# Performance work log

Measured on AMD Instinct MI355X. Metric: run time of the kernel, lower is better.

Reference implementation:

```python
import jax
import jax.numpy as jnp
from jax import lax

D_MODEL = 1024
BATCH = 16
SEQ = 256
DEPTH = 2
DEC_BATCH = 2
DEC_SEQ = 2048
PAST_LEN = 256

GRID_W = 64
HEAD_DIM = 64
NA_HEADS = 6
NA_WIN_ROWS = 8
NA_WIN_COLS = 16
ML_HEADS = 4
ML_CHUNK = 64
GQA_HEADS = 6
GQA_KV_HEADS = 2
Q_BLOCK = 128
ROPE_THETA = 10000.0
N_EXPERTS = 16
EC_CAPACITY = 2
EXPERT_HIDDEN = 2816
NORM_EPS = 1e-6
NA_W = NA_HEADS * HEAD_DIM
ML_W = ML_HEADS * HEAD_DIM
GQA_W = GQA_HEADS * HEAD_DIM
GQA_KV_W = GQA_KV_HEADS * HEAD_DIM
MIX_W = NA_W + ML_W + GQA_W
N_GATES = 4 * ML_HEADS
PROJ_SIZES = (NA_W, NA_W, NA_W, ML_W, ML_W, ML_W, ML_W, N_GATES, GQA_W, GQA_KV_W, GQA_KV_W)
PROJ_W = 3 * NA_W + 4 * ML_W + N_GATES + GQA_W + 2 * GQA_KV_W
DEEPNORM_ALPHA = (2 * DEPTH) ** 0.25
DEEPNORM_BETA = (8 * DEPTH) ** -0.25
ATTN_SCALE = HEAD_DIM ** -0.5
F32 = jnp.float32


def layer_norm(x, g, b):
    xf = x.astype(F32)
    mu = jnp.mean(xf, -1, keepdims=True)
    var = jnp.mean(jnp.square(xf - mu), -1, keepdims=True)
    return ((xf - mu) * lax.rsqrt(var + NORM_EPS) * g + b).astype(x.dtype)


def rms_norm(x, g):
    xf = x.astype(F32)
    return (xf * lax.rsqrt(jnp.mean(xf * xf, -1, keepdims=True) + NORM_EPS) * g).astype(x.dtype)


def adaln_modulation(cond, ada_w, ada_b):
    m = jax.nn.silu(cond) @ ada_w + ada_b
    return jnp.split(m, 6, axis=-1)


def modulate(x, shift, scale):
    return x * (1.0 + scale[:, None, :]) + shift[:, None, :]


def heads(a):
    return a.reshape(*a.shape[:-1], a.shape[-1] // HEAD_DIM, HEAD_DIM)


def split_projection(z):
    parts, start = [], 0
    for size in PROJ_SIZES:
        parts.append(z[..., start:start + size])
        start += size
    return parts


def axial_rope(n_tokens):
    t = jnp.arange(n_tokens)
    row = (t // GRID_W).astype(F32)
    col = (t % GRID_W).astype(F32)
    half = HEAD_DIM // 2
    inv = ROPE_THETA ** (-jnp.arange(0, half, 2, dtype=F32) / half)
    ang_r = row[:, None] * inv
    ang_c = col[:, None] * inv
    ang = jnp.concatenate([ang_r, ang_r, ang_c, ang_c], -1)
    return jnp.cos(ang), jnp.sin(ang)


def rotate_half(x):
    x1, x2 = jnp.split(x, 2, -1)
    return jnp.concatenate([-x2, x1], -1)


def apply_axial_rope(x, cos, sin):
    xf = x.astype(F32)
    xr, xc = jnp.split(xf, 2, -1)
    rot = jnp.concatenate([rotate_half(xr), rotate_half(xc)], -1)
    return (xf * cos[:, None, :] + rot * sin[:, None, :]).astype(x.dtype)


def dense_attention(q, k, v):
    B, S, Hq, d = q.shape
    Hk = k.shape[2]
    qg = q.reshape(B, S, Hk, Hq // Hk, d)
    s = jnp.einsum('bqhgd,bkhd->bhgqk', qg, k).astype(F32) * ATTN_SCALE
    p = jax.nn.softmax(s, -1).astype(v.dtype)
    o = jnp.einsum('bhgqk,bkhd->bqhgd', p, v)
    return o.reshape(B, S, Hq * d)


def neighbourhood_attention(q, k, v, rpb, ctx_k, ctx_v):
    B, L, H, d = q.shape
    rows = L // GRID_W
    kr = min(NA_WIN_ROWS, rows)
    kc = NA_WIN_COLS
    r = jnp.arange(rows)
    row_start = jnp.clip(r - kr // 2, 0, rows - kr)
    row_idx = row_start[:, None] + jnp.arange(kr)
    cq = jnp.arange(GRID_W)
    col_start = jnp.clip(cq - kc // 2, 0, GRID_W - kc)
    ck = jnp.arange(GRID_W)
    in_win = (ck[None, :] >= col_start[:, None]) & (ck[None, :] < col_start[:, None] + kc)
    dr = row_idx - r[:, None]
    dc = jnp.clip(ck[None, :] - cq[:, None], -(kc - 1), kc - 1)
    bias = rpb[:, dr[:, None, :, None] + NA_WIN_ROWS - 1, dc[None, :, None, :] + NA_WIN_COLS - 1]
    bias = jnp.transpose(bias, (1, 2, 0, 3, 4)).astype(F32)
    qg = q.reshape(B, rows, GRID_W, H, d)
    kg = k.reshape(B, rows, GRID_W, H, d)[:, row_idx]
    vg = v.reshape(B, rows, GRID_W, H, d)[:, row_idx]
    s_loc = jnp.einsum('brwhd,brjkhd->brwhjk', qg, kg).astype(F32) * ATTN_SCALE + bias[None]
    s_loc = jnp.where(in_win[None, None, :, None, None, :], s_loc, -jnp.inf)
    s_ctx = jnp.einsum('brwhd,bphd->brwhp', qg, ctx_k).astype(F32) * ATTN_SCALE
    n_loc = kr * GRID_W
    s = jnp.concatenate([s_loc.reshape(B, rows, GRID_W, H, n_loc), s_ctx], -1)
    p = jax.nn.softmax(s, -1).astype(v.dtype)
    p_loc = p[..., :n_loc].reshape(B, rows, GRID_W, H, kr, GRID_W)
    p_ctx = p[..., n_loc:]
    o = jnp.einsum('brwhjk,brjkhd->brwhd', p_loc, vg) + jnp.einsum('brwhp,bphd->brwhd', p_ctx, ctx_v)
    return o.reshape(B, L, H * d)


def gqa_latent(q, k, v, ctx_k, ctx_v):
    B, L, Hq, d = q.shape
    Hk = k.shape[2]
    keys = jnp.concatenate([ctx_k, k], 1)
    vals = jnp.concatenate([ctx_v, v], 1)
    qb = q.reshape(B, L // Q_BLOCK, Q_BLOCK, Hk, Hq // Hk, d).transpose(1, 0, 2, 3, 4, 5)

    def block(qi):
        s = jnp.einsum('bqhgd,bkhd->bhgqk', qi, keys).astype(F32) * ATTN_SCALE
        p = jax.nn.softmax(s, -1).astype(vals.dtype)
        return jnp.einsum('bhgqk,bkhd->bqhgd', p, vals)

    o = lax.map(block, qb)
    return o.transpose(1, 0, 2, 3, 4, 5).reshape(B, L, Hq * d)


def mlstm_chunked(q, k, v, log_i, log_f, c0, n0, m0):
    B, H, L, d = q.shape
    T = ML_CHUNK
    nc = L // T

    def to_chunks(a):
        return jnp.moveaxis(a.reshape(B, H, nc, T, *a.shape[3:]), 2, 0)

    xs = tuple(to_chunks(a) for a in (q, k, v, log_i, log_f))
    causal = jnp.tril(jnp.ones((T, T), bool))

    def step(carry, inp):
        c, n, m = carry
        qc, kc, vc, ic, fc = inp
        b = jnp.cumsum(fc, -1)
        dmat = b[..., :, None] - b[..., None, :] + ic[..., None, :]
        dmat = jnp.where(causal, dmat, -jnp.inf)
        m_inter = b + m[..., None]
        m_j = jnp.maximum(m_inter, jnp.max(dmat, -1))
        w = jnp.exp(dmat - m_j[..., None])
        decay = jnp.exp(m_inter - m_j)
        qk = jnp.einsum('bhjd,bhsd->bhjs', qc, kc) * w
        num = decay[..., None] * jnp.einsum('bhjk,bhkv->bhjv', qc, c) + jnp.einsum('bhjs,bhsv->bhjv', qk, vc)
        den = decay * jnp.einsum('bhjk,bhk->bhj', qc, n) + jnp.sum(qk, -1)
        h = num / jnp.maximum(jnp.abs(den), jnp.exp(-m_j))[..., None]
        b_last = b[..., -1]
        g = b_last[..., None] - b + ic
        m_new = jnp.maximum(b_last + m, jnp.max(g, -1))
        ws = jnp.exp(g - m_new[..., None])
        d_last = jnp.exp(b_last + m - m_new)
        c_new = d_last[..., None, None] * c + jnp.einsum('bhs,bhsk,bhsv->bhkv', ws, kc, vc)
        n_new = d_last[..., None] * n + jnp.einsum('bhs,bhsk->bhk', ws, kc)
        return (c_new, n_new, m_new), h

    (c, n, m), h = lax.scan(step, (c0, n0, m0), xs)
    h = jnp.moveaxis(h, 0, 2).reshape(B, H, L, d)
    return h, c, n, m


def mlstm_mix(ml, norm_g, c0, n0, m0):
    q, k, v, o, g = ml
    gi_f, gf_f, gi_b, gf_b = [jnp.swapaxes(a, 1, 2) for a in jnp.split(g.astype(F32), 4, -1)]
    c0, n0, m0 = c0.astype(F32), n0.astype(F32), m0.astype(F32)
    h_f, cf, nf, mf = mlstm_chunked(q, k, v, gi_f, jax.nn.log_sigmoid(gf_f), c0[:, 0], n0[:, 0], m0[:, 0])
    flip = lambda a: jnp.flip(a, 2)
    h_b, cb, nb, mb = mlstm_chunked(flip(q), flip(k), flip(v), flip(gi_b), jax.nn.log_sigmoid(flip(gf_b)),
                                    c0[:, 1], n0[:, 1], m0[:, 1])
    h = h_f + flip(h_b)
    mu = jnp.mean(h, -1, keepdims=True)
    var = jnp.mean(jnp.square(h - mu), -1, keepdims=True)
    h = (h - mu) * lax.rsqrt(var + NORM_EPS)
    B, H, L, d = h.shape
    h = jnp.swapaxes(h, 1, 2).reshape(B, L, H * d) * norm_g
    out = (h * jax.nn.sigmoid(o.astype(F32))).astype(o.dtype)
    return out, (jnp.stack([cf, cb], 1), jnp.stack([nf, nb], 1), jnp.stack([mf, mb], 1))


def mixer_inputs(h, w_in, b_gate, qk_norm_g):
    z = h @ w_in
    na_q, na_k, na_v, ml_q, ml_k, ml_v, ml_o, ml_g, gq_q, gq_k, gq_v = split_projection(z)
    to_bhld = lambda a: jnp.swapaxes(heads(a), 1, 2).astype(F32)
    na = (heads(na_q), heads(na_k), heads(na_v))
    ml = (to_bhld(ml_q), to_bhld(ml_k) * ATTN_SCALE, to_bhld(ml_v), ml_o, ml_g + b_gate)
    gq = (rms_norm(heads(gq_q), qk_norm_g[0]), rms_norm(heads(gq_k), qk_norm_g[1]), heads(gq_v))
    return na, ml, gq


def context_mixers(h, w_in, b_gate, qk_norm_g, ml_norm_g):
    na, ml, gq = mixer_inputs(h, w_in, b_gate, qk_norm_g)
    B = h.shape[0]
    zc = jnp.zeros((B, 2, ML_HEADS, HEAD_DIM, HEAD_DIM), F32)
    zn = jnp.zeros((B, 2, ML_HEADS, HEAD_DIM), F32)
    zm = jnp.zeros((B, 2, ML_HEADS), F32)
    out_a = dense_attention(*na)
    out_b, (sc, sn, sm) = mlstm_mix(ml, ml_norm_g, zc, zn, zm)
    out_c = dense_attention(*gq)
    mixed = jnp.concatenate([out_a, out_b, out_c], -1)
    return mixed, (na[1], na[2], gq[1], gq[2], sc, sn, sm)


def latent_mixers(h, w_in, b_gate, qk_norm_g, ml_norm_g, rpb, ck_a, cv_a, ck_c, cv_c, sc, sn, sm):
    na, ml, gq = mixer_inputs(h, w_in, b_gate, qk_norm_g)
    out_a = neighbourhood_attention(na[0], na[1], na[2], rpb, ck_a, cv_a)
    out_b, _ = mlstm_mix(ml, ml_norm_g, sc, sn, sm)
    cos, sin = axial_rope(h.shape[1])
    out_c = gqa_latent(apply_axial_rope(gq[0], cos, sin), apply_axial_rope(gq[1], cos, sin), gq[2], ck_c, cv_c)
    return jnp.concatenate([out_a, out_b, out_c], -1)


def expert_choice_ffn(x, router_w, w_gate, w_up, w_down):
    n = x.shape[0]
    cap = EC_CAPACITY * n // N_EXPERTS
    aff = jax.nn.softmax((x @ router_w).astype(F32), -1)
    g, idx = lax.top_k(aff.T, cap)
    xe = x[idx]
    hid = jax.nn.silu(jnp.einsum('ecd,edf->ecf', xe, w_gate)) * jnp.einsum('ecd,edf->ecf', xe, w_up)
# ... rest of the reference not shown
```

## Files before the change

### kernel.hip

```cpp
#ifndef EMU
#include <hip/hip_runtime.h>
#define DEV __device__ __forceinline__
#else
#define DEV static inline __attribute__((always_inline))
#endif
#include <stdint.h>
#include <stddef.h>

#ifndef CFG_D
#define CFG_D 1024
#define CFG_BATCH 16
#define CFG_SEQ 256
#define CFG_DEC_BATCH 2
#define CFG_DEC_SEQ 2048
#define CFG_PAST 256
#define CFG_EH 2816
#endif
constexpr int D = CFG_D, BATCH = CFG_BATCH, SEQ = CFG_SEQ, DEC_BATCH = CFG_DEC_BATCH, DEC_SEQ = CFG_DEC_SEQ, PAST = CFG_PAST, EH = CFG_EH;
constexpr int DEPTH = 2, HD = 64, NAH = 6, MLH = 4, GQH = 6, GQKV = 2, NEXP = 16, GRIDW = 64;
constexpr int NP = BATCH * SEQ, NS = DEC_BATCH * DEC_SEQ, NT = NP + NS, NCOND = 1 + DEC_BATCH;
constexpr int PROJ_W = 2832, MIXW = 1024;
constexpr int CAP_P = SEQ / 8, CAP_S = DEC_SEQ / 8, SLOTS = BATCH * CAP_P + DEC_BATCH * CAP_S;
constexpr int ROWS = DEC_SEQ / GRIDW, KR = ROWS < 8 ? ROWS : 8, KC = 16;
constexpr int NCH_P = SEQ / 64, NCH_S = DEC_SEQ / 64;
// ... 90 lines not shown
DEV float fexp(float x) {
#ifdef EMU
    return expf(x);
#else
    return __expf(x);
#endif
}
DEV float fexp2(float x) {
#ifdef EMU
    return exp2f(x);
#else
    return __builtin_amdgcn_exp2f(x);
#endif
}
DEV float frcp(float x) {
#ifdef EMU
    return 1.f / x;
#else
    return __builtin_amdgcn_rcpf(x);
#endif
}
DEV float sigmoidf_(float x) { return frcp(1.f + fexp(-x)); }
DEV float siluf_(float x) { return x * frcp(1.f + fexp(-x)); }
DEV float logsigmoidf_(float x) { return fminf(x, 0.f) - log1pf(expf(-fabsf(x))); }
DEV f16v mfma32(s8v a, s8v b, f16v c) {
#ifdef EMU
    return emu_mfma_32x32x16_bf16(a, b, c);
#else
    typedef __bf16 bf8 __attribute__((ext_vector_type(8)));
    return __builtin_amdgcn_mfma_f32_32x32x16_bf16(__builtin_bit_cast(bf8, a), __builtin_bit_cast(bf8, b), c, 0, 0, 0);
#endif
}
DEV s4v lds_tr16(const void* p) {
#ifdef EMU
    return emu_ds_read_tr16_b64(p);
#else
    typedef s4v __attribute__((address_space(3))) * lp;
    return __builtin_amdgcn_ds_read_tr16_b64_v4i16((lp)(p));
#endif
}
#ifdef EMU
DEV float wave_sum(float v) { for (int m = 32; m >= 1; m >>= 1) v += __shfl_xor(v, m); return v; }
#else
template <int CTRL, int RM> DEV float dpp_f(float v) { return __builtin_bit_cast(float, __builtin_amdgcn_update_dpp(0, __builtin_bit_cast(int, v), CTRL, RM, 0xF, false)); }
DEV float wave_sum(float v) {
    v += dpp_f<0xB1, 0xF>(v); v += dpp_f<0x4E, 0xF>(v); v += dpp_f<0x141, 0xF>(v); v += dpp_f<0x140, 0xF>(v);
    v += dpp_f<0x142, 0xA>(v); v += dpp_f<0x143, 0xC>(v);
// ... 246 lines not shown
        lstoreA(1, 1); lstoreB(1, b1);
        __syncthreads();
        gloadA((kt + 2) * 64, t2, 0);
        compute2(1, 0);
        lstoreA(0, 0);
        gloadA((kt + 2) * 64, t2, 1);
        gloadB((kt + 3) * 64, t2, b1);
        compute2(1, 2);
        lstoreA(0, 1); lstoreB(0, b0);
        __syncthreads();
    }
    }
    if (VAR & 32) { float t = 0.f; for (int i = 0; i < NTW; ++i) t += acc[i][0][0] + acc[i][1][5]; if (t == 123.456f) *(float*)smem = t; }
    else epi(acc);
}

DEV void phase_ada(const Params& p, char* smem) {
    const int tid = get_tid();
    float* siluS = (float*)smem;
    float* red = (float*)(smem + NCOND * D * 4);
    for (int i = tid; i < NCOND * D; i += 512) {
        const int cnd = i / D, k = i % D;
        const float c = cnd == 0 ? p.in[I_CCTX][k] : p.in[I_C][(cnd - 1) * D + k];
        siluS[i] = c / (1.f + expf(-c));
    }
    __syncthreads();
    constexpr int CPL = 6 * D / 32, NCHUNK = DEPTH * CPL, KG = D / 16;
    float* mods = (float*)(p.ws + WS_MODS);
    const int col = tid & 31, kg = tid >> 5;
    for (int u = blockIdx.x; u < NCHUNK; u += gridDim.x) {
        const int l = u / CPL, c0 = (u % CPL) * 32;
        const float* W = p.in[I_ADAW] + (size_t)l * D * 6 * D + c0 + col;
        float acc[NCOND];
#pragma unroll
        for (int c = 0; c < NCOND; ++c) acc[c] = 0.f;
#pragma unroll 8
        for (int k = kg * KG; k < kg * KG + KG; ++k) {
            const float w = W[(size_t)k * 6 * D];
#pragma unroll
            for (int c = 0; c < NCOND; ++c) acc[c] += siluS[c * D + k] * w;
        }
#pragma unroll
        for (int c = 0; c < NCOND; ++c) red[(kg * NCOND + c) * 32 + col] = acc[c];
        __syncthreads();
        if (tid < 32 * NCOND) {
            const int c = tid >> 5, cc = tid & 31;
            float s = 0.f;
            for (int g = 0; g < 16; ++g) s += red[(g * NCOND + c) * 32 + cc];
            mods[((size_t)l * NCOND + c) * 6 * D + c0 + cc] = s + p.in[I_ADAB][(size_t)l * 6 * D + c0 + cc];
        }
        __syncthreads();
    }
    const int gtid = blockIdx.x * 512 + tid, gsz = gridDim.x * 512;
    float* rope = (float*)(p.ws + WS_ROPE);
    for (int i = gtid; i < 64 * 16; i += gsz) {
        const int pos = i >> 4, fi = i & 15;
        const float inv = powf(10000.f, -(float)(2 * fi) / 32.f);
        const float ang = (float)pos * inv;
        rope[2 * i] = cosf(ang); rope[2 * i + 1] = sinf(ang);
    }
    constexpr int NNA = DEC_BATCH * DEPTH * PAST * NAH * HD, NGQ = DEC_BATCH * DEPTH * PAST * GQKV * HD;
    bf16_t* cnak = (bf16_t*)(p.ws + WS_CNAK); bf16_t* cnav = (bf16_t*)(p.ws + WS_CNAV);
    bf16_t* cgqk = (bf16_t*)(p.ws + WS_CGQK); bf16_t* cgqv = (bf16_t*)(p.ws + WS_CGQV);
    for (int i = gtid; i < NNA; i += gsz) { cnak[i] = f2bf(p.in[I_CNAK][i]); cnav[i] = f2bf(p.in[I_CNAV][i]); }
    for (int i = gtid; i < NGQ; i += gsz) { cgqk[i] = f2bf(p.in[I_CGQK][i]); cgqv[i] = f2bf(p.in[I_CGQV][i]); }
}

constexpr int EPL = D / 64;
constexpr int W16ROW = 20;
template <int MODE>
DEV void phase_rows(const Params& p, char* smem, int l) {
    const int tid = get_tid(), lane = tid & 63, wave = tid >> 6;
    float* W16 = (float*)smem;
    const bool need_w = (MODE == 1) || (l < DEPTH);
    if (need_w) {
        for (int i = tid; i < D * 4; i += 512) {
            const int k = i >> 2, q = i & 3;
            const float* src = (MODE == 1) ? p.in[I_RW] + ((size_t)l * D + k) * 16 + q * 4 : p.in[I_WIN] + ((size_t)l * D + k) * PROJ_W + 2176 + q * 4;
            *(f4v*)(W16 + k * W16ROW + q * 4) = *(const f4v*)src;
        }
    }
    __syncthreads();
// ... 21 lines not shown
#pragma unroll
                for (int j = 0; j < EPL; ++j) f[j] += bf2f(yr[lane + 64 * j]);
            }
#pragma unroll
            for (int j = 0; j < EPL; ++j) v[j] = ALPHA * xv[j] + gv[j] * f[j];
        } else {
            const float* u = (const float*)(p.ws + WS_U) + (size_t)t * D;
#pragma unroll
            for (int j = 0; j < EPL; ++j) v[j] = u[lane + 64 * j];
        }
        if (!(MODE == 0 && l == 0)) {
            const int li = (MODE == 0) ? (l - 1) * 2 + 1 : l * 2;
            const float* lg = p.in[I_LNG] + (size_t)li * D; const float* lb = p.in[I_LNB] + (size_t)li * D;
            float g[EPL], bb[EPL];
#pragma unroll
            for (int j = 0; j < EPL; ++j) { g[j] = lg[lane + 64 * j]; bb[j] = lb[lane + 64 * j]; }
            float s = 0.f;
#pragma unroll
            for (int j = 0; j < EPL; ++j) s += v[j];
            const float mu = wave_sum(s) * (1.f / D);
            float q = 0.f;
#pragma unroll
            for (int j = 0; j < EPL; ++j) { const float dlt = v[j] - mu; q += dlt * dlt; }
            const float rstd = 1.f / sqrtf(wave_sum(q) * (1.f / D) + EPS);
            float* dst = (MODE == 1) ? (float*)(p.ws + WS_X1) + (size_t)t * D
                       : (l == DEPTH) ? (t < NP ? p.out + O_YP + (size_t)t * D : p.out + O_YS + (size_t)(t - NP) * D) : (float*)(p.ws + WS_XBUF) + (size_t)t * D;
#pragma unroll
            for (int j = 0; j < EPL; ++j) { v[j] = (v[j] - mu) * rstd * g[j] + bb[j]; dst[lane + 64 * j] = v[j]; }
        }
        if (MODE == 1 || l < DEPTH) {
            const float* sh = mods + ((size_t)l * NCOND + cnd) * 6 * D + (MODE == 1 ? 3 * D : 0); const float* sc = sh + D;
            bf16_t* hb = (bf16_t*)(p.ws + (MODE == 1 ? WS_H2 : WS_HMOD)) + (size_t)t * D;
            {
                float s1[EPL], s0[EPL];
#pragma unroll
                for (int j = 0; j < EPL; ++j) { s1[j] = sc[lane + 64 * j]; s0[j] = sh[lane + 64 * j]; }
#pragma unroll
                for (int j = 0; j < EPL; ++j) { v[j] = v[j] * (1.f + s1[j]) + s0[j]; hb[lane + 64 * j] = f2bf(v[j]); }
            }
            CFENCE();
            float a16[16];
#pragma unroll
            for (int e = 0; e < 16; ++e) a16[e] = 0.f;
#pragma unroll
            for (int j = 0; j < EPL; ++j) {
                const float hv = v[j];
                const float* wr = W16 + (lane + 64 * j) * W16ROW;
#pragma unroll
                for (int q = 0; q < 4; ++q) { const f4v w4 = *(const f4v*)(wr + 4 * q); a16[4 * q] += hv * w4[0]; a16[4 * q + 1] += hv * w4[1]; a16[4 * q + 2] += hv * w4[2]; a16[4 * q + 3] += hv * w4[3]; }
                if (j & 1) CFENCE();
            }
            float mine = -1e30f;
#pragma unroll
            for (int e = 0; e < 16; ++e) { const float sm = wave_sum(a16[e]); if (lane == e) mine = sm; }
            if (MODE == 0) {
                if (lane < 16) ((float*)(p.ws + WS_GATES))[(size_t)t * 16 + lane] = mine + p.in[I_BGATE][l * 16 + lane];
            } else {
                float mx = mine;
                for (int m = 8; m >= 1; m >>= 1) mx = fmaxf(mx, __shfl_xor(mx, m));
                const float ex = lane < 16 ? expf(mine - mx) : 0.f;
                float sm = ex;
                for (int m = 8; m >= 1; m >>= 1) sm += __shfl_xor(sm, m);
                if (lane < 16) ((float*)(p.ws + WS_AFF))[(size_t)t * 16 + lane] = ex / sm;
            }
        }
    }
}

template <int NPL>
DEV void topk_wave(const Params& p, int tb, int cap, int sbase, int e, int lane) {
    const float* aff = (const float*)(p.ws + WS_AFF);
    int* idx = (int*)(p.ws + WS_IDX); float* gsel = (float*)(p.ws + WS_GSEL); int* tokslot = (int*)(p.ws + WS_TOKSLOT);
    unsigned bits[NPL];
#pragma unroll
    for (int i = 0; i < NPL; ++i) bits[i] = __builtin_bit_cast(unsigned, aff[(size_t)(tb + lane + 64 * i) * 16 + e]);
    unsigned T = 0u;
    for (int b = 30; b >= 0; --b) {
        const unsigned cand = T | (1u << b);
        int cnt = 0;
#pragma unroll
        for (int i = 0; i < NPL; ++i) cnt += __popcll(__ballot(bits[i] >= cand));
        if (cnt >= cap) T = cand;
    }
// ... 64 lines not shown
                if (seg >= 1 && isP) { f32out = 1; fbase = seg == 1 ? O_NAK : O_NAV; fhead = head; fheads = NAH; }
            } else if (cb < 2176) {
                const int seg = (cb - 1152) / 256, head = ((cb - 1152) % 256) / 64;
                dstb = (bf16_t*)(p.ws + (seg == 0 ? WS_MLQ : seg == 1 ? WS_MLK : seg == 2 ? WS_MLV : WS_MLO)) + (size_t)t0 * 256 + head * 64; dstride = 256;
                mode = seg == 1 ? 1 : 0;
            } else {
                const int c2 = cb - 2192;
                if (c2 < 384) { dstb = (bf16_t*)(p.ws + WS_GQQ) + (size_t)t0 * 384 + (c2 / 64) * 64; dstride = 384; mode = 2; }
                else if (c2 < 512) { const int head = (c2 - 384) / 64; dstb = (bf16_t*)(p.ws + WS_GQK) + (size_t)t0 * 128 + head * 64; dstride = 128; mode = 3;
                                     if (isP) { f32out = 1; fbase = O_GQK; fhead = head; fheads = GQKV; } }
                else { const int head = (c2 - 512) / 64; dstb = (bf16_t*)(p.ws + WS_GQV) + (size_t)t0 * 128 + head * 64; dstride = 128;
                       if (isP) { f32out = 1; fbase = O_GQV; fhead = head; fheads = GQKV; } }
            }
#pragma unroll
            for (int tt = 0; tt < 2; ++tt) {
                const int t = t0 + tt * 32 + l31;
                f16v v0 = acc[0][tt], v1 = acc[1][tt];
                if (mode == 1) { v0 *= ATT_SCALE; v1 *= ATT_SCALE; }
                if (mode >= 2) {
                    float ss = 0.f;
#pragma unroll
                    for (int r = 0; r < 16; ++r) ss += v0[r] * v0[r] + v1[r] * v1[r];
                    ss += __shfl_xor(ss, 32);
                    const float rn = 1.f / sqrtf(ss * (1.f / 64.f) + EPS);
                    const float* gq = p.in[I_QKG] + ((size_t)l * 2 + (mode == 2 ? 0 : 1)) * 64;
#pragma unroll
                    for (int r = 0; r < 16; ++r) {
                        const int d = (r & 3) + 8 * (r >> 2) + 4 * h;
                        v0[r] *= rn * gq[d]; v1[r] *= rn * gq[32 + d];
                    }
                }
                if (f32out) { const int bP = t / SEQ, sP = t % SEQ; store_head_f32(p.out + fbase + ((((size_t)bP * DEPTH + l) * SEQ + sP) * fheads + fhead) * 64, v0, v1, h); }
                if (mode >= 2 && !isP) {
                    const int pos = (t - NP) % DEC_SEQ, prow = pos / GRIDW, pcol = pos % GRIDW;
#pragma unroll
                    for (int rr = 0; rr < 8; ++rr) {
                        const int fi = (rr & 3) + 8 * ((rr >> 2) & 1) + 4 * h;
                        const float c0 = rope[(prow * 16 + fi) * 2], s0 = rope[(prow * 16 + fi) * 2 + 1];
                        const float c1 = rope[(pcol * 16 + fi) * 2], s1 = rope[(pcol * 16 + fi) * 2 + 1];
                        const float a_lo = v0[rr], a_hi = v0[rr + 8]; v0[rr] = a_lo * c0 - a_hi * s0; v0[rr + 8] = a_hi * c0 + a_lo * s0;
                        const float b_lo = v1[rr], b_hi = v1[rr + 8]; v1[rr] = b_lo * c1 - b_hi * s1; v1[rr + 8] = b_hi * c1 + b_lo * s1;
                    }
                }
                stage64_write_bf16(stg, tt, v0, v1, l31, h);
            }
            stage64_flush_bf16(stg, dstb, dstride, lane);
        });
// ... 33 lines not shown
                for (int i = 0; i < 8; ++i) {
                    const int r = (lane >> 3) + 8 * i, t = t0 + r;
                    const f4v a = *(const f4v*)(stg + r * LROW + (lane & 7) * 16);
                    const float* xr = (l == 0) ? (t < NP ? p.in[I_XP] + (size_t)t * D : p.in[I_XS] + (size_t)(t - NP) * D) : (const float*)(p.ws + WS_XBUF) + (size_t)t * D;
                    const f4v xv = *(const f4v*)(xr + f0);
                    f4v o;
#pragma unroll
                    for (int q = 0; q < 4; ++q) o[q] = ALPHA * xv[q] + gv[q] * a[q];
                    *(f4v*)(U + (size_t)t * D + f0) = o;
                }
                WAVE_SYNC();
            }
        });
    }
}

template <int VAR>
DEV void phase_gateup(const Params& p, char* smem, int l) {
    constexpr int NRB = SLOTS / 256, NCB = EH / 128, NU = NEXP * NCB * NRB;
    const int tid = get_tid(), lane = tid & 63, wave = tid >> 6, wm = wave & 3, wn = wave >> 2, h = lane >> 5, l31 = lane & 31;
    const bf16_t* h2 = (const bf16_t*)(p.ws + WS_H2);
    const int* idx = (const int*)(p.ws + WS_IDX);
    bf16_t* hid = (bf16_t*)(p.ws + WS_HID);
    const UnitIter it = unit_iter(NU);
    for (int u = it.i; u < it.end; u += it.step) {
        const int rb = u % NRB, cbk = (u / NRB) % NCB, e = u / (NRB * NCB);
        const int* ip = idx + e * SLOTS + rb * 256 + (tid >> 3);
        const unsigned a0 = ((unsigned)ip[0] * D + (tid & 7) * 8) * 2, a1 = ((unsigned)ip[64] * D + (tid & 7) * 8) * 2;
        const unsigned a2 = ((unsigned)ip[128] * D + (tid & 7) * 8) * 2, a3 = ((unsigned)ip[192] * D + (tid & 7) * 8) * 2;
#ifdef EMU
        const int bw = tid >> 6;
#else
        const int bw = __builtin_amdgcn_readfirstlane(tid >> 6);
#endif
        const int is_up = bw & 1, bkr = 2 * (bw >> 1) + ((tid >> 5) & 1), hc = 4 * (tid & 31);
        const int ncol = (hc >> 6) * 128 + (2 * ((hc >> 5) & 1) + is_up) * 32 + (hc & 31);
        const unsigned bvo = (unsigned)(cbk * 128 + hc) * 4 + (unsigned)bkr * (EH * 4);
        const unsigned blds = (unsigned)bkr * 576u + (unsigned)ncol * 2u;
        const float* wmat = (is_up ? p.in[I_WU] : p.in[I_WG]) + ((size_t)l * NEXP + e) * D * EH;
        gemm_tile<4, VAR>(smem, make_rsrc(h2), a0, a1, a2, a3, make_rsrc(wmat), bvo, blds, EH * 4, D, [&](f16v (&acc)[4][2]) {
            int lane_e = lane; VGPR_PIN(lane_e); const int lane = lane_e, l31 = lane_e & 31, h = lane_e >> 5; (void)l31; (void)h;
            char* stg = wave_stage_ptr(smem, wave);
#pragma unroll
            for (int tt = 0; tt < 2; ++tt)
#pragma unroll
                for (int pr = 0; pr < 2; ++pr)
#pragma unroll
                    for (int g = 0; g < 4; ++g) {
                        float o[4];
#pragma unroll
                        for (int q = 0; q < 4; ++q) o[q] = siluf_(acc[2 * pr][tt][4 * g + q]) * acc[2 * pr + 1][tt][4 * g + q];
                        stage64_write4(stg, tt * 32 + l31, pr * 32 + 8 * g + 4 * h, o[0], o[1], o[2], o[3]);
                    }
            stage64_flush_bf16(stg, hid + ((size_t)e * SLOTS + rb * 256 + wm * 64) * EH + cbk * 128 + wn * 64, EH, lane);
        });
    }
}

template <int VAR>
DEV void phase_down(const Params& p, char* smem, int l) {
    constexpr int NRB = SLOTS / 256, NCB = D / 256, NU = NEXP * NCB * NRB;
    const int tid = get_tid(), lane = tid & 63, wave = tid >> 6, wm = wave & 3, wn = wave >> 2, h = lane >> 5, l31 = lane & 31;
    const bf16_t* hid = (const bf16_t*)(p.ws + WS_HID);
    const float* gsel = (const float*)(p.ws + WS_GSEL);
    bf16_t* ye = (bf16_t*)(p.ws + WS_YE);
    const UnitIter it = unit_iter(NU);
    for (int u = it.i; u < it.end; u += it.step) {
        const int rb = u % NRB, cbk = (u / NRB) % NCB, e = u / (NRB * NCB);
        const unsigned ao = ((unsigned)(rb * 256 + (tid >> 3)) * EH + (tid & 7) * 8) * 2;
        const unsigned bvo = (unsigned)(cbk * 256 + 4 * (tid & 63)) * 4 + (unsigned)(tid >> 6) * (D * 4);
        const unsigned blds = (unsigned)(tid >> 6) * 576u + (unsigned)(tid & 63) * 8u;
        gemm_tile<4, VAR>(smem, make_rsrc(hid + (size_t)e * SLOTS * EH), ao, ao + 128u * EH, ao + 256u * EH, ao + 384u * EH, make_rsrc(p.in[I_WD] + ((size_t)l * NEXP + e) * EH * D), bvo, blds, D * 4, EH, [&](f16v (&acc)[4][2]) {
            int lane_e = lane; VGPR_PIN(lane_e); const int lane = lane_e, l31 = lane_e & 31, h = lane_e >> 5; (void)l31; (void)h;
            char* stg = wave_stage_ptr(smem, wave);
            const float gs0 = gsel[e * SLOTS + rb * 256 + wm * 64 + l31], gs1 = gsel[e * SLOTS + rb * 256 + wm * 64 + 32 + l31];
#pragma unroll
            for (int hb = 0; hb < 2; ++hb) {
#pragma unroll
// ... 142 lines not shown
            }
    }
}

DEV int ml_sidx(int grp, int b, int head, int c) { return grp == 0 ? ((b * MLH + head) * NCH_P + c) : BATCH * MLH * NCH_P + ((b * MLH + head) * NCH_S + c); }
DEV float lane_prefix_sum(float v, int lane) { for (int dlt = 1; dlt < 64; dlt <<= 1) { const float o = __shfl(v, lane - dlt); if (lane >= dlt) v += o; } return v; }
DEV float lane_prefix_max(float v, int lane) { for (int dlt = 1; dlt < 64; dlt <<= 1) { const float o = __shfl(v, lane - dlt); if (lane >= dlt) v = fmaxf(v, o); } return v; }

DEV void mlstm_summary_unit(const Params& p, char* smem, int grp, int b, int head, int c) {
    const int tid = get_tid(), lane = tid & 63, wave = tid >> 6, h = lane >> 5, l31 = lane & 31;
    char* KT = smem;
    char* VT = smem + 2 * ATT_TILE;
    float* wsS = (float*)(smem + 3 * ATT_TILE);
    float* scal = wsS + 128;
    const int tb = (grp == 0 ? b * SEQ : NP + b * DEC_SEQ) + c * 64;
    const float* gates = (const float*)(p.ws + WS_GATES);
    if (wave == 0) {
        const float* gr = gates + (size_t)(tb + lane) * 16;
        const float i_f = gr[head], lf_f = logsigmoidf_(gr[4 + head]), i_b = gr[8 + head], lf_b = logsigmoidf_(gr[12 + head]);
        const float pf = lane_prefix_sum(lf_f, lane), pb = lane_prefix_sum(lf_b, lane);
        const float tot_f = __shfl(pf, 63), tot_b = __shfl(pb, 63);
        const float g_f = (tot_f - pf) + i_f, g_b = (pb - lf_b) + i_b;
        const float G_f = wave_max(g_f), G_b = wave_max(g_b);
        wsS[lane] = expf(g_f - G_f); wsS[64 + lane] = expf(g_b - G_b);
        if (lane == 0) { scal[0] = tot_f; scal[1] = tot_b; scal[2] = G_f; scal[3] = G_b; }
    }
    __syncthreads();
    {
        const int tau = tid >> 3, ch = tid & 7;
        const u4v kv = *(const u4v*)((const bf16_t*)(p.ws + WS_MLK) + (size_t)(tb + tau) * 256 + head * 64 + ch * 8);
        const u4v vv = *(const u4v*)((const bf16_t*)(p.ws + WS_MLV) + (size_t)(tb + tau) * 256 + head * 64 + ch * 8);
        const float wf = wsS[tau], wb = wsS[64 + tau];
#pragma unroll
        for (int j = 0; j < 8; ++j) {
            const bf16_t kb = (bf16_t)(kv[j >> 1] >> (16 * (j & 1))), vb = (bf16_t)(vv[j >> 1] >> (16 * (j & 1)));
            const int dim = ch * 8 + j; const float kf = bf2f(kb);
            *(bf16_t*)(KT + dim * LROW + tau * 2) = f2bf(kf * wf);
            *(bf16_t*)(KT + ATT_TILE + dim * LROW + tau * 2) = f2bf(kf * wb);
            *(bf16_t*)(VT + dim * LROW + tau * 2) = vb;
        }
    }
    __syncthreads();
    float* sum = (float*)(p.ws + WS_MLSUM);
    const int sidx = ml_sidx(grp, b, head, c);
    {
        const int dir = wave >> 2, mi = (wave >> 1) & 1, ni = wave & 1;
        f16v acc = f16zero();
// ... 41 lines not shown
#pragma unroll
    for (int dir = 0; dir < 2; ++dir) {
        float C[8], nst = 0.f, m;
        if (grp == 0) {
#pragma unroll
            for (int i = 0; i < 8; ++i) C[i] = 0.f;
            m = 0.f;
        } else {
            const size_t sb = (((size_t)b * DEPTH + l) * 2 + dir) * MLH + head;
#pragma unroll
            for (int i = 0; i < 8; ++i) C[i] = p.in[I_SC][sb * 4096 + tid + 512 * i];
            if (tid < 64) nst = p.in[I_SN][sb * 64 + tid];
            m = p.in[I_SM][sb];
        }
        const int nsteps = dir == 0 ? c : nc - 1 - c;
        const bool fin = (grp == 0) && (dir == 0 ? c == nc - 1 : c == 0);
        {
            float A = 0.f, G = -1e30f;
            if (lane < nsteps) { const float* E = sum + (size_t)(ml_sidx(grp, b, head, dir == 0 ? lane : nc - 1 - lane) * 2 + dir) * MLSUM_STRIDE; A = E[4160]; G = E[4161]; }
            const float P = lane_prefix_sum(A, lane);
            const float T = __shfl(P, 63);
            const float ev = lane < nsteps ? G + (T - P) : -1e30f;
            const float mc = fmaxf(m + T, wave_max(ev));
            const float coef = lane < nsteps ? expf(ev - mc) : 0.f;
            const float coef0 = expf(m + T - mc);
#pragma unroll
            for (int i = 0; i < 8; ++i) C[i] *= coef0;
            nst *= coef0;
#pragma unroll 4
            for (int st = 0; st < nsteps; ++st) {
                const float* E = sum + (size_t)(ml_sidx(grp, b, head, dir == 0 ? st : nc - 1 - st) * 2 + dir) * MLSUM_STRIDE;
                const float cf = __shfl(coef, st);
#pragma unroll
                for (int i = 0; i < 8; ++i) C[i] += cf * E[tid + 512 * i];
                if (tid < 64) nst += cf * E[4096 + tid];
            }
            m = mc;
        }
#pragma unroll
        for (int i = 0; i < 8; ++i) { const int e = tid + 512 * i; *(bf16_t*)(CT + dir * ATT_TILE + (e & 63) * LROW + (e >> 6) * 2) = f2bf(C[i]); }
        if (tid < 64) nS[dir * 64 + tid] = nst;
        if (tid == 0) scal[dir] = m;
        if (fin) {
            const float* E = sum + (size_t)(ml_sidx(grp, b, head, c) * 2 + dir) * MLSUM_STRIDE;
            const float A = E[4160], G = E[4161];
            const float m_new = fmaxf(A + m, G);
            const float sc = expf(A + m - m_new), su = expf(G - m_new);
            const size_t ob = (((size_t)b * DEPTH + l) * 2 + dir) * MLH + head;
#pragma unroll
            for (int i = 0; i < 8; ++i) p.out[O_MC + ob * 4096 + tid + 512 * i] = sc * C[i] + su * E[tid + 512 * i];
            if (tid < 64) p.out[O_MN + ob * 64 + tid] = sc * nst + su * E[4096 + tid];
            if (tid == 0) p.out[O_MM + ob] = m_new;
        }
    }
    {
        const int row = tid >> 3, ch = tid & 7;
#pragma unroll
        for (int dir = 0; dir < 2; ++dir) {
            const int pr = dir ? 63 - row : row;
            *(u4v*)(Qs + dir * ATT_TILE + pr * LROW + ch * 16) = q_r;
            *(u4v*)(Ks + dir * ATT_TILE + pr * LROW + ch * 16) = k_r;
#pragma unroll
            for (int j = 0; j < 8; ++j) *(bf16_t*)(VT + dir * ATT_TILE + (ch * 8 + j) * LROW + pr * 2) = (bf16_t)(v_r[j >> 1] >> (16 * (j & 1)));
        }
    }
    __syncthreads();
    if (wave < 2) {
        const int dir = wave;
        const float ig = g_i, lf = logsigmoidf_(g_f);
        const float bj = lane_prefix_sum(lf, lane);
// ... 5 lines not shown
        float s = 0.f;
        for (int k = 0; k < 64; ++k) s += bf2f(*(const bf16_t*)(Qs + dir * ATT_TILE + lane * LROW + k * 2)) * nS[dir * 64 + k];
        qnS[dir * 64 + lane] = s;
    }
    __syncthreads();
    const int dir = wave >> 2, rt = (wave >> 1) & 1, jt = wave & 1;
    const int j = jt * 32 + l31;
    const float Mj = MjS[dir * 64 + j];
    {
        f16v acc = f16zero();
#pragma unroll
        for (int s4 = 0; s4 < 4; ++s4) {
            const s8v af = *(const s8v*)(Ks + dir * ATT_TILE + (rt * 32 + l31) * LROW + (16 * s4 + 8 * h) * 2);
            const s8v bf = *(const s8v*)(Qs + dir * ATT_TILE + j * LROW + (16 * s4 + 8 * h) * 2);
            acc = mfma32(af, bf, acc);
        }
        float dsum = 0.f;
#pragma unroll
        for (int g = 0; g < 4; ++g) {
            float o[4];
#pragma unroll
            for (int q = 0; q < 4; ++q) {
                const int s = rt * 32 + 8 * g + 4 * h + q;
                const float w = s <= j ? expf(aS[dir * 64 + s] - Mj) : 0.f;
                o[q] = acc[4 * g + q] * w; dsum += o[q];
            }
            u2v pk; pk[0] = pack2(o[0], o[1]); pk[1] = pack2(o[2], o[3]);
            *(u2v*)(QK + dir * ATT_TILE + j * LROW + (rt * 32 + 8 * g + 4 * h) * 2) = pk;
        }
        dsum += __shfl_xor(dsum, 32);
        if (h == 0) denp[(dir * 2 + rt) * 64 + j] = dsum;
    }
    __syncthreads();
    {
        const float mst = scal[dir];
        const float decay = expf(mst - Mj);
        f16v acc = f16zero();
#pragma unroll
        for (int s4 = 0; s4 < 4; ++s4) {
            const s8v af = *(const s8v*)(CT + dir * ATT_TILE + (rt * 32 + l31) * LROW + (16 * s4 + 8 * h) * 2);
            const s8v bf = *(const s8v*)(Qs + dir * ATT_TILE + j * LROW + (16 * s4 + 8 * h) * 2);
            acc = mfma32(af, bf, acc);
        }
        acc *= decay;
#pragma unroll
        for (int s4 = 0; s4 < 4; ++s4) {
            const s8v af = *(const s8v*)(VT + dir * ATT_TILE + (rt * 32 + l31) * LROW + (16 * s4 + 8 * h) * 2);
            const s8v bf = *(const s8v*)(QK + dir * ATT_TILE + j * LROW + (16 * s4 + 8 * h) * 2);
            acc = mfma32(af, bf, acc);
        }
        const float den = decay * qnS[dir * 64 + j] + denp[(dir * 2) * 64 + j] + denp[(dir * 2 + 1) * 64 + j];
        const float dn = fmaxf(fabsf(den), expf(-(bS[dir * 64 + j] + Mj)));
        const float inv = 1.f / dn;
#pragma unroll
        for (int g = 0; g < 4; ++g) { f4v o; o[0] = acc[4 * g] * inv; o[1] = acc[4 * g + 1] * inv; o[2] = acc[4 * g + 2] * inv; o[3] = acc[4 * g + 3] * inv;
            *(f4v*)(hS + (dir * 64 + j) * 68 + rt * 32 + 8 * g + 4 * h) = o; }
    }
    __syncthreads();
    {
        const int tau = tid >> 3, v8 = (tid & 7) * 8;
        float hv[8]; float s = 0.f;
#pragma unroll
        for (int q = 0; q < 8; ++q) { hv[q] = hS[tau * 68 + v8 + q] + hS[(64 + 63 - tau) * 68 + v8 + q]; s += hv[q]; }
        s += __shfl_xor(s, 1); s += __shfl_xor(s, 2); s += __shfl_xor(s, 4);
        const float mu = s * (1.f / 64.f);
        float qq = 0.f;
#pragma unroll
        for (int q = 0; q < 8; ++q) { const float dlt = hv[q] - mu; qq += dlt * dlt; }
        qq += __shfl_xor(qq, 1); qq += __shfl_xor(qq, 2); qq += __shfl_xor(qq, 4);
        const float rstd = 1.f / sqrtf(qq * (1.f / 64.f) + EPS);
        const int t = tb + tau;
        const u4v ov = o_r;
        const float* ng = p.in[I_MLG] + (size_t)l * 256 + head * 64 + v8;
        float o[8];
#pragma unroll
        for (int q = 0; q < 8; ++q) { const float og = bf2f((bf16_t)(ov[q >> 1] >> (16 * (q & 1)))); o[q] = (hv[q] - mu) * rstd * ng[q] * sigmoidf_(og); }
        u4v pk; pk[0] = pack2(o[0], o[1]); pk[1] = pack2(o[2], o[3]); pk[2] = pack2(o[4], o[5]); pk[3] = pack2(o[6], o[7]);
        *(u4v*)((bf16_t*)(p.ws + WS_MIXED) + (size_t)t * MIXW + 384 + head * 64 + v8) = pk;
    }
    __syncthreads();
}

DEV int queue_next(const Params& p, char* smem, int qi) {
    int* slot = (int*)(smem + SMEM_XB + 32);
    __syncthreads();
    if (threadIdx.x == 0) {
#ifdef EMU
        unsigned* w = (unsigned*)(p.ws + WS_BAR) + QUEUE_WORD0 + 64 * qi; *slot = (int)(*w)++;
#else
        *slot = (int)__hip_atomic_fetch_add((unsigned*)(p.ws + WS_BAR) + QUEUE_WORD0 + 64 * qi, 1u, __ATOMIC_RELAXED, __HIP_MEMORY_SCOPE_AGENT);
#endif
    }
    __syncthreads();
// ... 58 lines not shown
            d.out = mixed + (t0 + qb * 256) * MIXW + 640 + qh * 64;
        } else {
            int uu = u - (U_SG + U_SN + U_PN + U_PG); const int grp = uu >= U_MP ? 1 : 0; if (grp) uu -= U_MP;
            const int nch = grp ? NCH_S : NCH_P;
            mlstm_summary_unit(p, smem, grp, uu / (nch * MLH), (uu / nch) % MLH, uu % nch);
        }
        if (u < U_SG + U_SN + U_PN + U_PG) attn_unit(smem, d);
    }
}

DEV void phase_mlout(const Params& p, char* smem, int l) {
    constexpr int QB_S = DEC_SEQ / 256;
    constexpr int U_MS = DEC_BATCH * MLH * NCH_S, U_MP = BATCH * MLH * NCH_P, U_CB = DEC_BATCH * GQH * QB_S;
    const int tid = get_tid(), lane = tid & 63, wave = tid >> 6;
    for (int tk = blockIdx.x + gridDim.x * wave; tk < U_CB * 4; tk += gridDim.x * 8) {
        const int uu = tk >> 2, sl = tk & 3;
        const int qb = uu % QB_S, qh = (uu / QB_S) % GQH, b = uu / (QB_S * GQH);
        const float* p0 = (const float*)(p.ws + WS_PART) + (size_t)(2 * uu) * PART_STRIDE; const float* p1 = p0 + PART_STRIDE;
        const int q = sl * 64 + (lane >> 1) + 32 * 0, d0 = (lane & 1) * 32;
#pragma unroll
        for (int hq = 0; hq < 2; ++hq) {
            const int qq = q + 32 * hq;
            const float m0 = p0[256 * 64 + qq], m1 = p1[256 * 64 + qq], l0 = p0[256 * 64 + 256 + qq], l1 = p1[256 * 64 + 256 + qq];
            const float m = fmaxf(m0, m1), w0 = exp2f(m0 - m), w1 = exp2f(m1 - m);
            const float inv = 1.f / (l0 * w0 + l1 * w1);
            bf16_t* dst = (bf16_t*)(p.ws + WS_MIXED) + ((size_t)NP + (size_t)b * DEC_SEQ + qb * 256 + qq) * MIXW + 640 + qh * 64 + d0;
#pragma unroll
            for (int i = 0; i < 8; ++i) {
                const f4v a = *(const f4v*)(p0 + (size_t)qq * 64 + d0 + 4 * i), bb = *(const f4v*)(p1 + (size_t)qq * 64 + d0 + 4 * i);
                u2v pk; pk[0] = pack2((a[0] * w0 + bb[0] * w1) * inv, (a[1] * w0 + bb[1] * w1) * inv); pk[1] = pack2((a[2] * w0 + bb[2] * w1) * inv, (a[3] * w0 + bb[3] * w1) * inv);
                *(u2v*)(dst + 4 * i) = pk;
            }
        }
    }
    for (int u = blockIdx.x; u < U_MS + U_MP; u += gridDim.x) {
        const int grp = u < U_MS ? 1 : 0; const int uu = grp ? u : u - U_MS; const int nch = grp ? NCH_S : NCH_P;
        mlstm_output_unit(p, smem, l, grp, uu / (nch * MLH), (uu / nch) % MLH, uu % nch);
    }
}

constexpr int N_PHASES = 2 + 9 * DEPTH;
#ifndef EMU
typedef const __attribute__((address_space(4))) Params* KParamsPtr;
DEV void load_params(Params& p) {
    KParamsPtr kp = (KParamsPtr)__builtin_amdgcn_kernarg_segment_ptr();
    asm volatile("" : "+s"(kp));
#pragma unroll
// ... 114 lines not shown
```

Before: 1.464 ms.

## Split tail MoE gate/up tiles into half-width units and use fast math intrinsics

Changes the expert gate/up GEMM work split. When the grid and unit count divide by 8, units are grouped into eight chunks, and the tail tiles of each chunk are split into two 64-column halves, each computed with a narrower gemm_tile<2>. The aim is to even out load across blocks in the last wave. Separately, many expf, powf, sqrtf and log1pf calls are replaced with hardware fast-path intrinsics (exp, exp2, rcp, rsq, __logf, __sinf, __cosf), which trades some accuracy for fewer instructions.

```diff
diff --git a/kernel.hip b/kernel.hip
--- a/kernel.hip
+++ b/kernel.hip
@@ -136,7 +136,21 @@
 }
 DEV float sigmoidf_(float x) { return frcp(1.f + fexp(-x)); }
 DEV float siluf_(float x) { return x * frcp(1.f + fexp(-x)); }
-DEV float logsigmoidf_(float x) { return fminf(x, 0.f) - log1pf(expf(-fabsf(x))); }
+DEV float flog(float x) {
+#ifdef EMU
+    return logf(x);
+#else
+    return __logf(x);
+#endif
+}
+DEV float frsqrt(float x) {
+#ifdef EMU
+    return 1.f / sqrtf(x);
+#else
+    return __builtin_amdgcn_rsqf(x);
+#endif
+}
+DEV float logsigmoidf_(float x) { return fminf(x, 0.f) - flog(1.f + fexp(-fabsf(x))); }
 DEV f16v mfma32(s8v a, s8v b, f16v c) {
 #ifdef EMU
     return emu_mfma_32x32x16_bf16(a, b, c);
@@ -429,7 +443,7 @@
     for (int i = tid; i < NCOND * D; i += 512) {
         const int cnd = i / D, k = i % D;
         const float c = cnd == 0 ? p.in[I_CCTX][k] : p.in[I_C][(cnd - 1) * D + k];
-        siluS[i] = c / (1.f + expf(-c));
+        siluS[i] = c * frcp(1.f + fexp(-c));
     }
     __syncthreads();
     constexpr int CPL = 6 * D / 32, NCHUNK = DEPTH * CPL, KG = D / 16;
@@ -462,9 +476,13 @@
     float* rope = (float*)(p.ws + WS_ROPE);
     for (int i = gtid; i < 64 * 16; i += gsz) {
         const int pos = i >> 4, fi = i & 15;
-        const float inv = powf(10000.f, -(float)(2 * fi) / 32.f);
+        const float inv = fexp2(-(float)(2 * fi) * (13.287712379549449f / 32.f));
         const float ang = (float)pos * inv;
+#ifdef EMU
         rope[2 * i] = cosf(ang); rope[2 * i + 1] = sinf(ang);
+#else
+        rope[2 * i] = __cosf(ang); rope[2 * i + 1] = __sinf(ang);
+#endif
     }
     constexpr int NNA = DEC_BATCH * DEPTH * PAST * NAH * HD, NGQ = DEC_BATCH * DEPTH * PAST * GQKV * HD;
     bf16_t* cnak = (bf16_t*)(p.ws + WS_CNAK); bf16_t* cnav = (bf16_t*)(p.ws + WS_CNAV);
@@ -532,7 +550,7 @@
             float q = 0.f;
 #pragma unroll
             for (int j = 0; j < EPL; ++j) { const float dlt = v[j] - mu; q += dlt * dlt; }
-            const float rstd = 1.f / sqrtf(wave_sum(q) * (1.f / D) + EPS);
+            const float rstd = frsqrt(wave_sum(q) * (1.f / D) + EPS);
             float* dst = (MODE == 1) ? (float*)(p.ws + WS_X1) + (size_t)t * D
                        : (l == DEPTH) ? (t < NP ? p.out + O_YP + (size_t)t * D : p.out + O_YS + (size_t)(t - NP) * D) : (float*)(p.ws + WS_XBUF) + (size_t)t * D;
 #pragma unroll
@@ -568,7 +586,7 @@
             } else {
                 float mx = mine;
                 for (int m = 8; m >= 1; m >>= 1) mx = fmaxf(mx, __shfl_xor(mx, m));
-                const float ex = lane < 16 ? expf(mine - mx) : 0.f;
+                const float ex = lane < 16 ? fexp(mine - mx) : 0.f;
                 float sm = ex;
                 for (int m = 8; m >= 1; m >>= 1) sm += __shfl_xor(sm, m);
                 if (lane < 16) ((float*)(p.ws + WS_AFF))[(size_t)t * 16 + lane] = ex / sm;
@@ -679,7 +697,7 @@
 #pragma unroll
                     for (int r = 0; r < 16; ++r) ss += v0[r] * v0[r] + v1[r] * v1[r];
                     ss += __shfl_xor(ss, 32);
-                    const float rn = 1.f / sqrtf(ss * (1.f / 64.f) + EPS);
+                    const float rn = frsqrt(ss * (1.f / 64.f) + EPS);
                     const float* gq = p.in[I_QKG] + ((size_t)l * 2 + (mode == 2 ? 0 : 1)) * 64;
 #pragma unroll
                     for (int r = 0; r < 16; ++r) {
@@ -759,8 +777,18 @@
     const bf16_t* h2 = (const bf16_t*)(p.ws + WS_H2);
     const int* idx = (const int*)(p.ws + WS_IDX);
     bf16_t* hid = (bf16_t*)(p.ws + WS_HID);
-    const UnitIter it = unit_iter(NU);
-    for (int u = it.i; u < it.end; u += it.step) {
+    constexpr int TPC = NU / 8;
+#ifdef GU_FORCE_HALF
+    constexpr int HT = GU_FORCE_HALF;
+#else
+    constexpr int HT = (NU % 8 == 0 && TPC % 32 == 16) ? 16 : 0;
+#endif
+    constexpr int UPC = TPC + HT;
+    const bool chunked = (gridDim.x & 7) == 0 && (NU & 7) == 0;
+    const UnitIter it = unit_iter(chunked ? 8 * UPC : NU);
+    for (int uu = it.i; uu < it.end; uu += it.step) {
+        int u = uu, half = -1;
+        if (chunked) { const int x = uu / UPC, v = uu % UPC; if (v < TPC - HT) u = x * TPC + v; else { const int hv = v - (TPC - HT); u = x * TPC + (TPC - HT) + (hv >> 1); half = hv & 1; } }
         const int rb = u % NRB, cbk = (u / NRB) % NCB, e = u / (NRB * NCB);
         const int* ip = idx + e * SLOTS + rb * 256 + (tid >> 3);
         const unsigned a0 = ((unsigned)ip[0] * D + (tid & 7) * 8) * 2, a1 = ((unsigned)ip[64] * D + (tid & 7) * 8) * 2;
@@ -770,11 +798,13 @@
 #else
         const int bw = __builtin_amdgcn_readfirstlane(tid >> 6);
 #endif
-        const int is_up = bw & 1, bkr = 2 * (bw >> 1) + ((tid >> 5) & 1), hc = 4 * (tid & 31);
+        const int is_up = bw & 1;
+        const float* wmat = (is_up ? p.in[I_WU] : p.in[I_WG]) + ((size_t)l * NEXP + e) * D * EH;
+        if (half < 0) {
+        const int bkr = 2 * (bw >> 1) + ((tid >> 5) & 1), hc = 4 * (tid & 31);
         const int ncol = (hc >> 6) * 128 + (2 * ((hc >> 5) & 1) + is_up) * 32 + (hc & 31);
         const unsigned bvo = (unsigned)(cbk * 128 + hc) * 4 + (unsigned)bkr * (EH * 4);
         const unsigned blds = (unsigned)bkr * 576u + (unsigned)ncol * 2u;
-        const float* wmat = (is_up ? p.in[I_WU] : p.in[I_WG]) + ((size_t)l * NEXP + e) * D * EH;
         gemm_tile<4, VAR>(smem, make_rsrc(h2), a0, a1, a2, a3, make_rsrc(wmat), bvo, blds, EH * 4, D, [&](f16v (&acc)[4][2]) {
             int lane_e = lane; VGPR_PIN(lane_e); const int lane = lane_e, l31 = lane_e & 31, h = lane_e >> 5; (void)l31; (void)h;
             char* stg = wave_stage_ptr(smem, wave);
@@ -791,6 +821,30 @@
                     }
             stage64_flush_bf16(stg, hid + ((size_t)e * SLOTS + rb * 256 + wm * 64) * EH + cbk * 128 + wn * 64, EH, lane);
         });
+        } else {
+        const int bkr = 4 * (bw >> 1) + ((tid >> 4) & 3), hc = 4 * (tid & 15);
+        const int ncol = (hc >> 5) * 64 + is_up * 32 + (hc & 31);
+        const unsigned bvo = (unsigned)(cbk * 128 + half * 64 + hc) * 4 + (unsigned)bkr * (EH * 4);
+        const unsigned blds = (unsigned)bkr * 320u + (unsigned)ncol * 2u;
+        gemm_tile<2, VAR>(smem, make_rsrc(h2), a0, a1, a2, a3, make_rsrc(wmat), bvo, blds, EH * 4, D, [&](f16v (&acc)[2][2]) {
+            int lane_e = lane; VGPR_PIN(lane_e); const int lane = lane_e, l31 = lane_e & 31, h = lane_e >> 5; (void)l31; (void)h;
+            char* stg = wave_stage_ptr(smem, wave);
+#pragma unroll
+            for (int tt = 0; tt < 2; ++tt)
+#pragma unroll
+                for (int g = 0; g < 4; ++g) {
+                    float o[4];
+#pragma unroll
+                    for (int q = 0; q < 4; ++q) o[q] = siluf_(acc[0][tt][4 * g + q]) * acc[1][tt][4 * g + q];
+                    stage64_write4(stg, tt * 32 + l31, 8 * g + 4 * h, o[0], o[1], o[2], o[3]);
+                }
+            WAVE_SYNC();
+            bf16_t* dst0 = hid + ((size_t)e * SLOTS + rb * 256 + wm * 64) * EH + cbk * 128 + half * 64 + wn * 32;
+#pragma unroll
+            for (int i = 0; i < 4; ++i) { const int r = (lane >> 2) + 16 * i, c = lane & 3; const u4v v = *(const u4v*)(stg + r * LROW + c * 16); *(u4v*)(dst0 + (size_t)r * EH + c * 8) = v; }
+            WAVE_SYNC();
+        });
+        }
     }
 }
 
@@ -979,7 +1033,7 @@
         const float tot_f = __shfl(pf, 63), tot_b = __shfl(pb, 63);
         const float g_f = (tot_f - pf) + i_f, g_b = (pb - lf_b) + i_b;
         const float G_f = wave_max(g_f), G_b = wave_max(g_b);
-        wsS[lane] = expf(g_f - G_f); wsS[64 + lane] = expf(g_b - G_b);
+        wsS[lane] = fexp(g_f - G_f); wsS[64 + lane] = fexp(g_b - G_b);
         if (lane == 0) { scal[0] = tot_f; scal[1] = tot_b; scal[2] = G_f; scal[3] = G_b; }
     }
     __syncthreads();
@@ -1067,8 +1121,8 @@
             const float T = __shfl(P, 63);
             const float ev = lane < nsteps ? G + (T - P) : -1e30f;
             const float mc = fmaxf(m + T, wave_max(ev));
-            const float coef = lane < nsteps ? expf(ev - mc) : 0.f;
-            const float coef0 = expf(m + T - mc);
+            const float coef = lane < nsteps ? fexp(ev - mc) : 0.f;
+            const float coef0 = fexp(m + T - mc);
 #pragma unroll
             for (int i = 0; i < 8; ++i) C[i] *= coef0;
             nst *= coef0;
@@ -1090,7 +1144,7 @@
             const float* E = sum + (size_t)(ml_sidx(grp, b, head, c) * 2 + dir) * MLSUM_STRIDE;
             const float A = E[4160], G = E[4161];
             const float m_new = fmaxf(A + m, G);
-            const float sc = expf(A + m - m_new), su = expf(G - m_new);
+            const float sc = fexp(A + m - m_new), su = fexp(G - m_new);
             const size_t ob = (((size_t)b * DEPTH + l) * 2 + dir) * MLH + head;
 #pragma unroll
             for (int i = 0; i < 8; ++i) p.out[O_MC + ob * 4096 + tid + 512 * i] = sc * C[i] + su * E[tid + 512 * i];
@@ -1142,7 +1196,7 @@
 #pragma unroll
             for (int q = 0; q < 4; ++q) {
                 const int s = rt * 32 + 8 * g + 4 * h + q;
-                const float w = s <= j ? expf(aS[dir * 64 + s] - Mj) : 0.f;
+                const float w = s <= j ? fexp(aS[dir * 64 + s] - Mj) : 0.f;
                 o[q] = acc[4 * g + q] * w; dsum += o[q];
             }
             u2v pk; pk[0] = pack2(o[0], o[1]); pk[1] = pack2(o[2], o[3]);
@@ -1154,7 +1208,7 @@
     __syncthreads();
     {
         const float mst = scal[dir];
-        const float decay = expf(mst - Mj);
+        const float decay = fexp(mst - Mj);
         f16v acc = f16zero();
 #pragma unroll
         for (int s4 = 0; s4 < 4; ++s4) {
@@ -1170,7 +1224,7 @@
             acc = mfma32(af, bf, acc);
         }
         const float den = decay * qnS[dir * 64 + j] + denp[(dir * 2) * 64 + j] + denp[(dir * 2 + 1) * 64 + j];
-        const float dn = fmaxf(fabsf(den), expf(-(bS[dir * 64 + j] + Mj)));
+        const float dn = fmaxf(fabsf(den), fexp(-(bS[dir * 64 + j] + Mj)));
         const float inv = 1.f / dn;
 #pragma unroll
         for (int g = 0; g < 4; ++g) { f4v o; o[0] = acc[4 * g] * inv; o[1] = acc[4 * g + 1] * inv; o[2] = acc[4 * g + 2] * inv; o[3] = acc[4 * g + 3] * inv;
@@ -1188,7 +1242,7 @@
 #pragma unroll
         for (int q = 0; q < 8; ++q) { const float dlt = hv[q] - mu; qq += dlt * dlt; }
         qq += __shfl_xor(qq, 1); qq += __shfl_xor(qq, 2); qq += __shfl_xor(qq, 4);
-        const float rstd = 1.f / sqrtf(qq * (1.f / 64.f) + EPS);
+        const float rstd = frsqrt(qq * (1.f / 64.f) + EPS);
         const int t = tb + tau;
         const u4v ov = o_r;
         const float* ng = p.in[I_MLG] + (size_t)l * 256 + head * 64 + v8;
@@ -1293,7 +1347,7 @@
         for (int hq = 0; hq < 2; ++hq) {
             const int qq = q + 32 * hq;
             const float m0 = p0[256 * 64 + qq], m1 = p1[256 * 64 + qq], l0 = p0[256 * 64 + 256 + qq], l1 = p1[256 * 64 + 256 + qq];
-            const float m = fmaxf(m0, m1), w0 = exp2f(m0 - m), w1 = exp2f(m1 - m);
+            const float m = fmaxf(m0, m1), w0 = fexp2(m0 - m), w1 = fexp2(m1 - m);
             const float inv = 1.f / (l0 * w0 + l1 * w1);
             bf16_t* dst = (bf16_t*)(p.ws + WS_MIXED) + ((size_t)NP + (size_t)b * DEC_SEQ + qb * 256 + qq) * MIXW + 640 + qh * 64 + d0;
 #pragma unroll
```

New measurement: 1.446 ms. Within noise of the previous version (-1.2%).
